# Optimization experiments

Hardware: AMD Instinct MI355X
Metric: run time of the kernel (lower is better)

Reference implementation:

```python
import jax, jax.numpy as jnp
from jax import lax
import numpy as np

D_MODEL = 1024
BATCH = 8
SEQ = 2048
DEPTH = 1

MIX_WIDTH = D_MODEL
HG_WIDTH = MIX_WIDTH // 2
HG_HEAD_DIM = 128
HG_HEADS = HG_WIDTH // HG_HEAD_DIM
GL_WIDTH = MIX_WIDTH - HG_WIDTH
GL_HEADS = 4
GL_DV = GL_WIDTH // GL_HEADS
GL_DK = GL_DV // 2
GL_QK = GL_HEADS * GL_DK
GATE_RANK = 16
GATE_TAU = 16.0
CHUNK = 16
N_GROUPS = 8
EXPERTS_PER_GROUP = 8
N_EXPERTS = N_GROUPS * EXPERTS_PER_GROUP
TOP_K = 2
D_EXPERT = D_MODEL // 2
MOE_BLOCK = 128
DEEPNORM_ALPHA = (2.0 * DEPTH) ** 0.25
DEEPNORM_BETA = (8.0 * DEPTH) ** -0.25
LN_EPS = 1e-5
IN_SPLITS = (HG_WIDTH, HG_WIDTH, HG_WIDTH, HG_WIDTH, GL_QK, GL_QK, GL_WIDTH, GATE_RANK, GL_WIDTH)
IN_COLS = sum(IN_SPLITS)


def layer_norm(x, g, b):
    xf = x.astype(jnp.float32)
    mu = jnp.mean(xf, -1, keepdims=True)
    var = jnp.mean(jnp.square(xf - mu), -1, keepdims=True)
    return ((xf - mu) * lax.rsqrt(var + LN_EPS) * g.astype(jnp.float32) + b.astype(jnp.float32)).astype(x.dtype)


def head_rms_norm(o, gain):
    B, T, H, dv = o.shape
    o = o * lax.rsqrt(jnp.mean(jnp.square(o), -1, keepdims=True) + LN_EPS)
    return o.reshape(B, T, H * dv) * gain.astype(jnp.float32)


def to_chunks(t):
    B, T, H, d = t.shape
    return t.reshape(B, T // CHUNK, CHUNK, H, d).transpose(0, 3, 1, 2, 4)


def chunk_gla(q, k, v, log_g):
    B, T, H, dk = q.shape
    dv = v.shape[-1]
    q, k, v, lg = [to_chunks(t.astype(jnp.float32)) for t in (q, k, v, log_g)]
    b = jnp.cumsum(lg, axis=3)
    b_last = b[..., -1:, :]
    causal = jnp.tril(jnp.ones((CHUNK, CHUNK), bool))[:, :, None]
    diff = b[..., :, None, :] - b[..., None, :, :]
    decay = jnp.exp(jnp.where(causal, diff, -jnp.inf))
    scores = jnp.einsum('bhntsk,bhnsk->bhnts', q[..., :, None, :] * decay, k)
    o_intra = jnp.einsum('bhnts,bhnsv->bhntv', scores, v)
    u = jnp.einsum('bhnsk,bhnsv->bhnkv', k * jnp.exp(b_last - b), v)
    g_chunk = jnp.exp(b_last[..., 0, :])

    def step(S, inp):
        g_n, u_n = inp
        return g_n[..., None] * S + u_n, S

    _, s_prev = lax.scan(step, jnp.zeros((B, H, dk, dv), jnp.float32),
                         (jnp.moveaxis(g_chunk, 2, 0), jnp.moveaxis(u, 2, 0)))
    s_prev = jnp.moveaxis(s_prev, 0, 2)
    o_inter = jnp.einsum('bhntk,bhnkv->bhntv', q * jnp.exp(b), s_prev)
    o = o_intra + o_inter
    return o.transpose(0, 2, 3, 1, 4).reshape(B, T, H, dv)


def hybrid_mixer(x, w_in, w_a2, b_a, lb, norm_h, norm_g, w_out):
    B, T, _ = x.shape
    split_at = [int(i) for i in np.cumsum(IN_SPLITS)[:-1]]
    hq, hf, hi, hg, gq, gk, gv, ga, gg = jnp.split(x @ w_in, split_at, axis=-1)

    f = lb + (1.0 - lb) * jax.nn.sigmoid(hf.astype(jnp.float32))
    o_h = chunk_gla((hq * HG_HEAD_DIM ** -0.5).reshape(B, T, HG_HEADS, HG_HEAD_DIM),
                    (1.0 - f).reshape(B, T, HG_HEADS, HG_HEAD_DIM),
                    hi.reshape(B, T, HG_HEADS, HG_HEAD_DIM),
                    jnp.log(f).reshape(B, T, HG_HEADS, HG_HEAD_DIM))
    o_h = head_rms_norm(o_h, norm_h) * jax.nn.silu(hg.astype(jnp.float32))

    log_a = jax.nn.log_sigmoid((ga @ w_a2 + b_a).astype(jnp.float32)) / GATE_TAU
    o_g = chunk_gla((gq * GL_DK ** -0.5).reshape(B, T, GL_HEADS, GL_DK),
                    gk.reshape(B, T, GL_HEADS, GL_DK),
                    gv.reshape(B, T, GL_HEADS, GL_DV),
                    log_a.reshape(B, T, GL_HEADS, GL_DK))
    o_g = head_rms_norm(o_g, norm_g) * jax.nn.silu(gg.astype(jnp.float32))

    o = jnp.concatenate([o_h, o_g], axis=-1).astype(x.dtype)
    return o @ w_out


def hierarchical_moe(x, w_group_router, w_expert_router, w_gate, w_up, w_down):
    B, T, D = x.shape
    n_tok = B * T
    xf = x.reshape(n_tok, D)
    p_group = jax.nn.softmax((xf @ w_group_router).astype(jnp.float32), axis=-1)
    p_top_group, g_idx = lax.top_k(p_group, 1)
    e_logits = (xf @ w_expert_router).astype(jnp.float32).reshape(n_tok, N_GROUPS, EXPERTS_PER_GROUP)
    e_logits = jnp.take_along_axis(e_logits, g_idx[:, :, None], axis=1)[:, 0]
    p_top, e_local = lax.top_k(jax.nn.softmax(e_logits, axis=-1), TOP_K)
    gates = p_top_group * p_top / jnp.sum(p_top, -1, keepdims=True)
    expert_id = g_idx * EXPERTS_PER_GROUP + e_local

    n_assign = n_tok * TOP_K
    flat_e = expert_id.reshape(-1)
    flat_tok = jnp.repeat(jnp.arange(n_tok, dtype=jnp.int32), TOP_K)
    flat_w = gates.reshape(-1)
    order = jnp.argsort(flat_e)
    sorted_e = flat_e[order]
    counts = jnp.bincount(flat_e, length=N_EXPERTS)
    starts = jnp.cumsum(counts) - counts
    padded = (counts + MOE_BLOCK - 1) // MOE_BLOCK * MOE_BLOCK
    padded_ends = jnp.cumsum(padded)
    padded_starts = padded_ends - padded
    dest = padded_starts[sorted_e] + jnp.arange(n_assign, dtype=jnp.int32) - starts[sorted_e]
    n_blocks = -(-n_assign // MOE_BLOCK) + N_EXPERTS
    n_slots = n_blocks * MOE_BLOCK
    slot_tok = jnp.full((n_slots,), n_tok, jnp.int32).at[dest].set(flat_tok[order])
    slot_w = jnp.zeros((n_slots,), jnp.float32).at[dest].set(flat_w[order])
    block_expert = jnp.minimum(
        jnp.searchsorted(padded_ends, jnp.arange(n_blocks, dtype=jnp.int32) * MOE_BLOCK, side='right'),
        N_EXPERTS - 1)
    x_pad = jnp.concatenate([xf, jnp.zeros((1, D), xf.dtype)], axis=0)
    xb = x_pad[slot_tok].reshape(n_blocks, MOE_BLOCK, D)

    def expert_block(args):
        xb_, e = args
        h = jax.nn.silu(xb_ @ w_gate[e]) * (xb_ @ w_up[e])
        return h @ w_down[e]

    yb = lax.map(expert_block, (xb, block_expert)).reshape(n_slots, D)
    y = jnp.zeros((n_tok + 1, D), jnp.float32).at[slot_tok].add(yb.astype(jnp.float32) * slot_w[:, None])
    return y[:n_tok].astype(x.dtype).reshape(B, T, D)


def setup_inputs(seed: int = 0) -> dict:
    key = jax.random.key(seed)
    ks = jax.random.split(key, 20)
    L = DEPTH
    f32 = jnp.float32

    def nrm(k, shape, scale):
        return jax.random.normal(k, shape, f32) * scale

    col_scale = jnp.concatenate([jnp.full((n,), DEEPNORM_BETA if i in (2, 6) else 1.0, f32)
                                 for i, n in enumerate(IN_SPLITS)])
    return {
        'x': nrm(ks[0], (BATCH, SEQ, D_MODEL), 1.0),
        'w_in': nrm(ks[1], (L, D_MODEL, IN_COLS), D_MODEL ** -0.5) * col_scale,
        'w_a2': nrm(ks[2], (L, GATE_RANK, GL_QK), GATE_RANK ** -0.5),
        'b_a': nrm(ks[3], (L, GL_QK), 0.1),
        'lb_logits': nrm(ks[4], (L + 1, HG_WIDTH), 0.5),
        'norm_h': 1.0 + nrm(ks[5], (L, HG_WIDTH), 0.02),
        'norm_g': 1.0 + nrm(ks[6], (L, GL_WIDTH), 0.02),
        'w_out': nrm(ks[7], (L, MIX_WIDTH, D_MODEL), MIX_WIDTH ** -0.5 * DEEPNORM_BETA),
        'ln1_g': 1.0 + nrm(ks[8], (L, D_MODEL), 0.02),
        'ln1_b': nrm(ks[9], (L, D_MODEL), 0.02),
        'w_group_router': nrm(ks[10], (L, D_MODEL, N_GROUPS), D_MODEL ** -0.5),
        'w_expert_router': nrm(ks[11], (L, D_MODEL, N_EXPERTS), D_MODEL ** -0.5),
        'w_gate': nrm(ks[12], (L, N_EXPERTS, D_MODEL, D_EXPERT), D_MODEL ** -0.5 * DEEPNORM_BETA),
        'w_up': nrm(ks[13], (L, N_EXPERTS, D_MODEL, D_EXPERT), D_MODEL ** -0.5 * DEEPNORM_BETA),
        'w_down': nrm(ks[14], (L, N_EXPERTS, D_EXPERT, D_MODEL), D_EXPERT ** -0.5 * DEEPNORM_BETA),
        'ln2_g': 1.0 + nrm(ks[15], (L, D_MODEL), 0.02),
        'ln2_b': nrm(ks[16], (L, D_MODEL), 0.02),
    }


def reference(x, w_in, w_a2, b_a, lb_logits, norm_h, norm_g, w_out, ln1_g, ln1_b,
              w_group_router, w_expert_router, w_gate, w_up, w_down, ln2_g, ln2_b):
    lb_all = jnp.cumsum(jax.nn.softmax(lb_logits.astype(jnp.float32), axis=0), axis=0)
    for l in range(DEPTH):
        h = hybrid_mixer(x, w_in[l], w_a2[l], b_a[l], lb_all[l], norm_h[l], norm_g[l], w_out[l])
        x = layer_norm(DEEPNORM_ALPHA * x + h, ln1_g[l], ln1_b[l])
        h = hierarchical_moe(x, w_group_router[l], w_expert_router[l], w_gate[l], w_up[l], w_down[l])
        x = layer_norm(DEEPNORM_ALPHA * x + h, ln2_g[l], ln2_b[l])
    return x
```

## Files before the change

kernel.hip:

```cpp
#include <hip/hip_runtime.h>
#include <hip/hip_cooperative_groups.h>
#include <cstdio>
namespace cg = cooperative_groups;

#ifndef SINGLE
#define SINGLE 1
#endif

typedef unsigned short u16;
typedef __attribute__((ext_vector_type(8))) short bf16x8;
typedef __attribute__((ext_vector_type(4))) short bf16x4;
typedef __attribute__((ext_vector_type(4))) float f32x4;
typedef __bf16 bf16x2_t __attribute__((ext_vector_type(2)));
typedef float f32x2_t __attribute__((ext_vector_type(2)));
typedef unsigned u32x4 __attribute__((ext_vector_type(4)));
typedef unsigned u32x2 __attribute__((ext_vector_type(2)));

constexpr int NTOK = 16384;
constexpr int SEQ = 2048;
constexpr int DM = 1024;
constexpr int INC = 3600;
constexpr int NEXP = 64;
constexpr int DEXP = 512;
constexpr int CAP = 32768;
// ... 136 lines not shown
        v[3] = pack2(rb[BBF ? 0 : 8 * j + 6], rb[BBF ? 0 : 8 * j + 7]);
        *(u32x4*)&Bs[bc * LDT + (((kh * 4 + j) ^ ((bc >> 1) & 7)) << 3)] = v;
      }
    }
  };

  gload(0);
  sstore(0);
  __syncthreads();
  int cur = 0;
  for (int k0 = 0; k0 < K; k0 += BK) {
    if (k0 + BK < K) gload(k0 + BK);
    const u16* As = As0 + cur * (GEMM_SMEM / 2);
    const u16* Bs = As + BM * LDT;
    {
      bf16x8 af[2][4], bfr[2][4];
#pragma unroll
      for (int ks = 0; ks < 2; ks++) {
#pragma unroll
        for (int mi = 0; mi < 4; mi++) af[ks][mi] = *(const bf16x8*)&As[(wm * 64 + mi * 16 + l15) * LDT + (((ks * 4 + kg) ^ swz) << 3)];
#pragma unroll
        for (int ni = 0; ni < 4; ni++) bfr[ks][ni] = *(const bf16x8*)&Bs[(wn * 64 + ni * 16 + l15) * LDT + (((ks * 4 + kg) ^ swz) << 3)];
      }
      __builtin_amdgcn_sched_barrier(0);
#pragma unroll
      for (int ks = 0; ks < 2; ks++)
#pragma unroll
        for (int mi = 0; mi < 4; mi++)
#pragma unroll
          for (int ni = 0; ni < 4; ni++)
            acc[mi][ni] = __builtin_amdgcn_mfma_f32_16x16x32_bf16(bfr[ks][ni], af[ks][mi], acc[mi][ni], 0, 0, 0);
      __builtin_amdgcn_sched_barrier(0);
    }
    if (k0 + BK < K) sstore(cur ^ 1);
    __syncthreads();
    cur ^= 1;
  }
  epi(acc, wm * 64 + l15, wn * 64 + kg * 4);
}


__device__ void transpose_tile(const float* W, int ld, int N, int k0, int n0, u16* WT, int K, char* smem) {
  u16* T = (u16*)smem;
  const int tid = threadIdx.x;
  __syncthreads();
  {
    const int r = tid >> 4, c4 = (tid & 15) * 4;
#pragma unroll
    for (int i = 0; i < 4; i++) {
      const int k = r + 16 * i;
      float4 v = make_float4(0.f, 0.f, 0.f, 0.f);
      if (n0 + c4 < N) v = *(const float4*)&W[(size_t)(k0 + k) * ld + n0 + c4];
      T[(c4 + 0) * 72 + k] = f2bf(v.x); T[(c4 + 1) * 72 + k] = f2bf(v.y);
      T[(c4 + 2) * 72 + k] = f2bf(v.z); T[(c4 + 3) * 72 + k] = f2bf(v.w);
    }
  }
  __syncthreads();
  {
    const int n = tid >> 2, seg = (tid & 3) * 16;
    if (n0 + n < N) {
      u32x4 a = *(const u32x4*)&T[n * 72 + seg], b = *(const u32x4*)&T[n * 72 + seg + 8];
      *(u32x4*)&WT[(size_t)(n0 + n) * K + k0 + seg] = a;
      *(u32x4*)&WT[(size_t)(n0 + n) * K + k0 + seg + 8] = b;
    }
  }
}
__device__ void phaseP0(const Params& p, char* smem) {
  if (blockIdx.x == 0 && threadIdx.x < 64) p.cnt[threadIdx.x] = 0;
  constexpr int NTI = 57 * 16, NTO = 16 * 16;
  for (int u = blockIdx.x; u < NTI + NTO; u += gridDim.x) {
    if (u < NTI) transpose_tile(p.w_in, INC, INC, (u % 16) * 64, (u / 16) * 64, p.WinT, DM, smem);
    else { const int v = u - NTI; transpose_tile(p.w_out, DM, DM, (v % 16) * 64, (v / 16) * 64, p.WoutT, DM, smem); }
  }
  const size_t n4 = (size_t)NTOK * DM / 4;
  for (size_t i = blockIdx.x * (size_t)256 + threadIdx.x; i < n4; i += (size_t)gridDim.x * 256) {
    float4 v = ((const float4*)p.x)[i];
    uint2 o; o.x = pack2(v.x, v.y); o.y = pack2(v.z, v.w);
    ((uint2*)p.XB)[i] = o;
  }
}

__device__ void phaseA(const Params& p, char* smem) {
  xcd_queue_run(p.bar + QW_BASE, 464, smem + 2 * GEMM_SMEM + 800, [&](int j, int q) {
    const int pj = j >> 1, odd = j & 1;
    int mt, nt;
    if (q < 384) { mt = q / 3; nt = 7 * pj + odd * 4 + q % 3; }
    else if (q < 448) { mt = odd * 64 + (q - 384); nt = 7 * pj + 3; }
    else { mt = 16 * j + (q - 448); nt = 28; }
    const int m0 = mt * 128, n0 = nt * 128;
    const u16* xa = p.XB + (size_t)m0 * DM;
    auto rowf = [&](int r) { return (const void*)(xa + (size_t)r * DM); };
    auto colf = [&](int c) { int n = n0 + c; if (n > INC - 1) n = INC - 1; return (const void*)(p.WinT + (size_t)n * DM); };
    auto epi = [&](f32x4 (&acc)[4][4], int mb, int nb) {
#pragma unroll
      for (int mi = 0; mi < 4; mi++)
#pragma unroll
        for (int ni = 0; ni < 4; ni++) {
          const int m = m0 + mb + mi * 16, n = n0 + nb + ni * 16;
          f32x4 v = acc[mi][ni];
          if (n >= INC) continue;
          if (n >= 512 && n < 1024) {
            const int c = n - 512;
            float lf[4], kf[4];
#pragma unroll
            for (int r = 0; r < 4; r++) {
              float lbv = sigmoidf(p.lb[c + r] - p.lb[512 + c + r]);
              float sg = sigmoidf(v[r]);
              float f = lbv + (1.f - lbv) * sg;
              lf[r] = __logf(f);
              kf[r] = (1.f - lbv) * (1.f - sg);
            }
            *(float4*)&p.LF[(size_t)m * 512 + c] = make_float4(lf[0], lf[1], lf[2], lf[3]);
            uint2 o; o.x = pack2(kf[0], kf[1]); o.y = pack2(kf[2], kf[3]);
            *(uint2*)&p.P[(size_t)m * INC + n] = o;
          } else if (n >= 3072 && n < 3088) {
            *(float4*)&p.GA[(size_t)m * 16 + (n - 3072)] = make_float4(v[0], v[1], v[2], v[3]);
          } else {
            if (n < 512) { v *= 0.08838834764831845f; }
            else if ((n >= 1536 && n < 2048) || n >= 3088) {
#pragma unroll
              for (int r = 0; r < 4; r++) v[r] = siluf(v[r]);
            } else if (n >= 2048 && n < 2304) { v *= 0.125f; }
            uint2 o; o.x = pack2(v[0], v[1]); o.y = pack2(v[2], v[3]);
            *(uint2*)&p.P[(size_t)m * INC + n] = o;
          }
        }
    };
    gemm_tile<true, true>(smem, DM, rowf, colf, INC, epi);
  });
}

__device__ __forceinline__ float dpp_scan_add(float x) {
  int xi;
  xi = __builtin_amdgcn_update_dpp(0, __float_as_int(x), 0x111, 0xf, 0xf, true); x += __int_as_float(xi);
  xi = __builtin_amdgcn_update_dpp(0, __float_as_int(x), 0x112, 0xf, 0xf, true); x += __int_as_float(xi);
  xi = __builtin_amdgcn_update_dpp(0, __float_as_int(x), 0x114, 0xf, 0xf, true); x += __int_as_float(xi);
  xi = __builtin_amdgcn_update_dpp(0, __float_as_int(x), 0x118, 0xf, 0xf, true); x += __int_as_float(xi);
  return x;
}


__device__ __forceinline__ float dpp_row_bcast15(float x) {
  return __int_as_float(__builtin_amdgcn_update_dpp(0, __float_as_int(x), 0x15F, 0xf, 0xf, false));
}
__device__ __forceinline__ float dpp_row_sum(float x) {
  x += __int_as_float(__builtin_amdgcn_update_dpp(0, __float_as_int(x), 0x128, 0xf, 0xf, false));
  x += __int_as_float(__builtin_amdgcn_update_dpp(0, __float_as_int(x), 0x124, 0xf, 0xf, false));
  x += __int_as_float(__builtin_amdgcn_update_dpp(0, __float_as_int(x), 0x122, 0xf, 0xf, false));
  x += __int_as_float(__builtin_amdgcn_update_dpp(0, __float_as_int(x), 0x121, 0xf, 0xf, false));
  return x;
}

#define STAGE() do { } while (0)
template <int DK, bool HG, int MODE>
__device__ void recur_unit(const Params& p, char* smem, int b, int h, char* img, int nstart, int nstep) {
  constexpr int IMG = (2 * 16 * (DK + 8) + DK * 20 + 128 * 20) * 2 + DK * 4;
  constexpr int NIM = (IMG + 4095) / 4096;
  constexpr int KPT = DK / 16;
  constexpr int NKS = DK / 32;
  constexpr int NKT = DK / 16;
  constexpr int LQ = DK + 8;
  u16* Qt = (u16*)smem;
  u16* Kt = Qt + 16 * LQ;
  u16* KhT = Kt + 16 * LQ;
  u16* VT = KhT + DK * 20;
  float* Gch = (float*)(VT + 128 * 20);
  float* SS = Gch + DK;
  float* Wa = SS + 64;
  u16* GT = (u16*)(smem + 20480);
  u16* OT = (u16*)(smem + 24832);

  const int tid = threadIdx.x, lane = tid & 63, w = tid >> 6, l15 = lane & 15, kg = lane >> 4;
  const int t = tid & 15, kgp = tid >> 4, k0 = kgp * KPT;
  const int qcol = HG ? (h * 128) : (2048 + h * 64);
  const int kcol = HG ? (512 + h * 128) : (2304 + h * 64);
  const int vcol = HG ? (1024 + h * 128) : (2560 + h * 128);
  const int gcol = HG ? (1536 + h * 128) : (3088 + h * 128);
  const int ocol = HG ? (h * 128) : (512 + h * 128);
  const float* gain = HG ? p.norm_h : p.norm_g;

  float ba[KPT];
  if (!HG && MODE == 1) {
    __syncthreads();
    for (int i = tid; i < 16 * 64; i += 256) Wa[i] = p.w_a2[(i >> 6) * 256 + h * 64 + (i & 63)];
#pragma unroll
    for (int i = 0; i < KPT; i++) ba[i] = p.b_a[h * 64 + k0 + i];
    __syncthreads();
  }
  const float g0 = gain[h * 128 + w * 32 + l15], g1 = gain[h * 128 + w * 32 + 16 + l15];

  f32x4 S[NKT][2];
#pragma unroll
  for (int i = 0; i < NKT; i++) { S[i][0] = f32x4{0, 0, 0, 0}; S[i][1] = f32x4{0, 0, 0, 0}; }

  float4 pl[4];
  uint4 pq, pk, pv;
  u16 psg[8];
  u32x4 imA[NIM], imB[NIM];
  u16 psgB[8];
  auto prefetch = [&](int n, u32x4 (&im)[NIM], u16 (&psg)[8]) {
    if (MODE == 2) {
      const char* src = img + (size_t)n * IMG;
#pragma unroll
      for (int i = 0; i < NIM; i++) if (tid * 16 + 4096 * i < IMG) im[i] = *(const u32x4*)(src + tid * 16 + 4096 * i);
      {
        const u32x4 g = *(const u32x4*)(p.P + ((size_t)b * SEQ + n * 16 + (tid >> 4)) * INC + gcol + (tid & 15) * 8);
        psg[0] = (u16)(g[0] & 0xffff); psg[1] = (u16)(g[0] >> 16); psg[2] = (u16)(g[1] & 0xffff); psg[3] = (u16)(g[1] >> 16);
        psg[4] = (u16)(g[2] & 0xffff); psg[5] = (u16)(g[2] >> 16); psg[6] = (u16)(g[3] & 0xffff); psg[7] = (u16)(g[3] >> 16);
      }
      return;
    }
    const size_t tok = (size_t)b * SEQ + n * 16 + t;
    const u16* prow = p.P + tok * INC;
    if (HG) {
      pl[0] = *(const float4*)&p.LF[tok * 512 + h * 128 + k0];
      pl[1] = *(const float4*)&p.LF[tok * 512 + h * 128 + k0 + 4];
      pq = *(const uint4*)&prow[qcol + k0];
      pk = *(const uint4*)&prow[kcol + k0];
    } else {
#pragma unroll
      for (int i = 0; i < 4; i++) pl[i] = *(const float4*)&p.GA[tok * 16 + 4 * i];
      uint2 a = *(const uint2*)&prow[qcol + k0];
      uint2 c = *(const uint2*)&prow[kcol + k0];
      pq.x = a.x; pq.y = a.y; pk.x = c.x; pk.y = c.y;
    }
    pv = *(const uint4*)&prow[vcol + kgp * 8];
  };

  constexpr int PFD = (MODE == 2) ? 2 : 1;
  auto step = [&](int n, u32x4 (&im)[NIM], u16 (&psg)[8]) {
    float sgate[8];
    if (MODE == 2) {
#pragma unroll
      for (int i = 0; i < NIM; i++) if (tid * 16 + 4096 * i < IMG) *(u32x4*)(smem + tid * 16 + 4096 * i) = im[i];
      {
        u32x4 g;
        g[0] = (unsigned)psg[0] | ((unsigned)psg[1] << 16); g[1] = (unsigned)psg[2] | ((unsigned)psg[3] << 16);
        g[2] = (unsigned)psg[4] | ((unsigned)psg[5] << 16); g[3] = (unsigned)psg[6] | ((unsigned)psg[7] << 16);
        *(u32x4*)&GT[(tid >> 4) * 136 + (tid & 15) * 8] = g;
      }
      __builtin_amdgcn_sched_barrier(0);
      if (n + PFD * nstep < SEQ / 16) prefetch(n + PFD * nstep, im, psg);
      __builtin_amdgcn_sched_barrier(0);
    } else {
    float lg[KPT], qv[KPT], kv[KPT];
    if (HG) {
      lg[0] = pl[0].x; lg[1] = pl[0].y; lg[2] = pl[0].z; lg[3] = pl[0].w;
      if (KPT > 4) { lg[4 % KPT] = pl[1].x; lg[5 % KPT] = pl[1].y; lg[6 % KPT] = pl[1].z; lg[7 % KPT] = pl[1].w; }
    } else {
      float ga[16] = {pl[0].x, pl[0].y, pl[0].z, pl[0].w, pl[1].x, pl[1].y, pl[1].z, pl[1].w,
                      pl[2].x, pl[2].y, pl[2].z, pl[2].w, pl[3].x, pl[3].y, pl[3].z, pl[3].w};
      float z[4] = {ba[0], ba[1], ba[2], ba[3]};
#pragma unroll
      for (int r = 0; r < 16; r++) {
        float4 wv = *(const float4*)&Wa[r * 64 + k0];
        z[0] += ga[r] * wv.x; z[1] += ga[r] * wv.y; z[2] += ga[r] * wv.z; z[3] += ga[r] * wv.w;
      }
#pragma unroll
      for (int i = 0; i < 4; i++) {
        float sp = fmaxf(-z[i], 0.f) + __logf(1.f + __expf(-fabsf(z[i])));
        lg[i] = -sp * (1.f / 16.f);
      }
    }
    {
      unsigned qq[4] = {pq.x, pq.y, pq.z, pq.w}, kk[4] = {pk.x, pk.y, pk.z, pk.w};
#pragma unroll
      for (int i = 0; i < KPT / 2; i++) {
        qv[2 * i] = bflo(qq[i]); qv[2 * i + 1] = bfhi(qq[i]);
        kv[2 * i] = bflo(kk[i]); kv[2 * i + 1] = bfhi(kk[i]);
      }
    }
    {
      unsigned vv[4] = {pv.x, pv.y, pv.z, pv.w};
#pragma unroll
      for (int i = 0; i < 4; i++) {
        VT[(kgp * 8 + 2 * i) * 20 + t] = (u16)(vv[i] & 0xffff);
        VT[(kgp * 8 + 2 * i + 1) * 20 + t] = (u16)(vv[i] >> 16);
      }
    }
    __builtin_amdgcn_sched_barrier(0);
    if (n + nstep < SEQ / 16) prefetch(n + nstep, im, psg);
    __builtin_amdgcn_sched_barrier(0);
    float qt[KPT], kt[KPT], kh[KPT];
#pragma unroll
    for (int i = 0; i < KPT; i++) {
      float bcum = dpp_scan_add(lg[i]);
      float bl = dpp_row_bcast15(bcum);
      qt[i] = qv[i] * __expf(bcum);
      kt[i] = kv[i] * __expf(-bcum);
      kh[i] = kv[i] * __expf(bl - bcum);
      if (t == 15) Gch[k0 + i] = __expf(bl);
      KhT[(k0 + i) * 20 + t] = f2bf(kh[i]);
    }
    if (KPT == 8) {
      uint4 a, c;
      a.x = pack2(qt[0], qt[1]); a.y = pack2(qt[2], qt[3]); a.z = pack2(qt[4 % KPT], qt[5 % KPT]); a.w = pack2(qt[6 % KPT], qt[7 % KPT]);
      c.x = pack2(kt[0], kt[1]); c.y = pack2(kt[2], kt[3]); c.z = pack2(kt[4 % KPT], kt[5 % KPT]); c.w = pack2(kt[6 % KPT], kt[7 % KPT]);
      *(uint4*)&Qt[t * LQ + k0] = a;
      *(uint4*)&Kt[t * LQ + k0] = c;
    } else {
      uint2 a, c;
      a.x = pack2(qt[0], qt[1]); a.y = pack2(qt[2], qt[3]);
      c.x = pack2(kt[0], kt[1]); c.y = pack2(kt[2], kt[3]);
      *(uint2*)&Qt[t * LQ + k0] = a;
      *(uint2*)&Kt[t * LQ + k0] = c;
    }
    }
    __syncthreads();
    if (MODE == 1) {
      char* dst = img + (size_t)n * IMG;
#pragma unroll
      for (int i = 0; i < NIM; i++) if (tid * 16 + 4096 * i < IMG) *(u32x4*)(dst + tid * 16 + 4096 * i) = *(const u32x4*)(smem + tid * 16 + 4096 * i);
      __syncthreads();
      return;
    }

    STAGE();
    f32x4 sc = f32x4{0, 0, 0, 0};
    bf16x8 qf[NKS];
#pragma unroll
    for (int st = 0; st < NKS; st++) {
      bf16x4 q0 = *(const bf16x4*)&Qt[l15 * LQ + 32 * st + kg * 4];
      bf16x4 q1 = *(const bf16x4*)&Qt[l15 * LQ + 32 * st + 16 + kg * 4];
      bf16x4 c0 = *(const bf16x4*)&Kt[l15 * LQ + 32 * st + kg * 4];
      bf16x4 c1 = *(const bf16x4*)&Kt[l15 * LQ + 32 * st + 16 + kg * 4];
      qf[st] = bf16x8{q0[0], q0[1], q0[2], q0[3], q1[0], q1[1], q1[2], q1[3]};
      bf16x8 kf = bf16x8{c0[0], c0[1], c0[2], c0[3], c1[0], c1[1], c1[2], c1[3]};
      sc = __builtin_amdgcn_mfma_f32_16x16x32_bf16(kf, qf[st], sc, 0, 0, 0);
    }
    STAGE();
#pragma unroll
    for (int r = 0; r < 4; r++) if (kg * 4 + r > l15) sc[r] = 0.f;
    bf16x4 pA;
    {
      unsigned a = pack2(sc[0], sc[1]), c = pack2(sc[2], sc[3]);
      pA = bf16x4{(short)(a & 0xffff), (short)(a >> 16), (short)(c & 0xffff), (short)(c >> 16)};
    }
    bf16x4 vf[2];
    f32x4 o[2], oin[2];
    bf16x8 sbv[2][NKS];
#pragma unroll
    for (int vt = 0; vt < 2; vt++) {
      vf[vt] = *(const bf16x4*)&VT[(w * 32 + vt * 16 + l15) * 20 + kg * 4];
#pragma unroll
      for (int st = 0; st < NKS; st++) {
        unsigned s0 = pack2(S[2 * st][vt][0], S[2 * st][vt][1]), s1 = pack2(S[2 * st][vt][2], S[2 * st][vt][3]);
        unsigned s2 = pack2(S[2 * st + 1][vt][0], S[2 * st + 1][vt][1]), s3 = pack2(S[2 * st + 1][vt][2], S[2 * st + 1][vt][3]);
        sbv[vt][st] = bf16x8{(short)(s0 & 0xffff), (short)(s0 >> 16), (short)(s1 & 0xffff), (short)(s1 >> 16),
                           (short)(s2 & 0xffff), (short)(s2 >> 16), (short)(s3 & 0xffff), (short)(s3 >> 16)};
      }
    }
    STAGE();
#pragma unroll
    for (int vt = 0; vt < 2; vt++) {
      o[vt] = __builtin_amdgcn_mfma_f32_16x16x16bf16_1k(pA, vf[vt], f32x4{0, 0, 0, 0}, 0, 0, 0);
      oin[vt] = f32x4{0, 0, 0, 0};
#pragma unroll
      for (int st = 0; st < NKS; st++) oin[vt] = __builtin_amdgcn_mfma_f32_16x16x32_bf16(qf[st], sbv[vt][st], oin[vt], 0, 0, 0);
    }
    STAGE();
    bf16x4 khf[NKT];
#pragma unroll
    for (int kt2 = 0; kt2 < NKT; kt2++) {
      khf[kt2] = *(const bf16x4*)&KhT[(16 * kt2 + l15) * 20 + kg * 4];
      float4 g4 = *(const float4*)&Gch[16 * kt2 + kg * 4];
      f32x4 gv = f32x4{g4.x, g4.y, g4.z, g4.w};
      S[kt2][0] *= gv; S[kt2][1] *= gv;
    }
    STAGE();
#pragma unroll
    for (int kt2 = 0; kt2 < NKT; kt2++) {
#pragma unroll
      for (int vt = 0; vt < 2; vt++)
        S[kt2][vt] = __builtin_amdgcn_mfma_f32_16x16x16bf16_1k(khf[kt2], vf[vt], S[kt2][vt], 0, 0, 0);
    }
    STAGE();
    float ss[4];
#pragma unroll
    for (int r = 0; r < 4; r++) {
      o[0][r] += oin[0][r]; o[1][r] += oin[1][r];
      float s = o[0][r] * o[0][r] + o[1][r] * o[1][r];
      s = dpp_row_sum(s);
      ss[r] = s;
    }
    if (l15 == 0) *(float4*)&SS[w * 16 + kg * 4] = make_float4(ss[0], ss[1], ss[2], ss[3]);
    __syncthreads();
    {
      float4 a0 = *(const float4*)&SS[0 * 16 + kg * 4], a1 = *(const float4*)&SS[1 * 16 + kg * 4];
      float4 a2 = *(const float4*)&SS[2 * 16 + kg * 4], a3 = *(const float4*)&SS[3 * 16 + kg * 4];
      float tot[4] = {a0.x + a1.x + a2.x + a3.x, a0.y + a1.y + a2.y + a3.y, a0.z + a1.z + a2.z + a3.z, a0.w + a1.w + a2.w + a3.w};
#pragma unroll
      for (int r = 0; r < 4; r++) {
        const float rstd = rsqrtf(tot[r] * (1.f / 128.f) + LN_EPS);
        const int li = (kg * 4 + r) * 136 + w * 32 + l15;
        sgate[r] = bf2f(GT[li]); sgate[4 + r] = bf2f(GT[li + 16]);
        OT[li] = f2bf(o[0][r] * rstd * g0 * sgate[r]);
        OT[li + 16] = f2bf(o[1][r] * rstd * g1 * sgate[4 + r]);
      }
    }
    __syncthreads();
    *(u32x4*)(p.O + ((size_t)b * SEQ + n * 16 + (tid >> 4)) * DM + ocol + (tid & 15) * 8) = *(const u32x4*)&OT[(tid >> 4) * 136 + (tid & 15) * 8];
  };
  if (MODE == 2) {
    prefetch(0, imA, psg);
    prefetch(1, imB, psgB);
    for (int n = 0; n < SEQ / 16; n += 2) { step(n, imA, psg); step(n + 1, imB, psgB); }
  } else {
    prefetch(nstart, imA, psg);
    for (int n = nstart; n < SEQ / 16; n += nstep) step(n, imA, psg);
  }
}

constexpr size_t IMGH_SZ = (2 * 16 * 136 + 128 * 20 + 128 * 20) * 2 + 128 * 4;
constexpr size_t IMGG_SZ = (2 * 16 * 72 + 64 * 20 + 128 * 20) * 2 + 64 * 4;
__device__ void phaseB0(const Params& p, char* smem) {
  const int nparts = gridDim.x >> 6;
  if ((int)blockIdx.x >= nparts * 64) return;
  const int u = blockIdx.x & 63, part = blockIdx.x >> 6;
  __syncthreads();
  if (u < 32) recur_unit<128, true, 1>(p, smem, u >> 2, u & 3, p.IMGH + (size_t)u * 128 * IMGH_SZ, part, nparts);
  else recur_unit<64, false, 1>(p, smem, (u - 32) >> 2, u & 3, p.IMGG + (size_t)(u - 32) * 128 * IMGG_SZ, part, nparts);
}
__device__ void phaseB(const Params& p, char* smem) {
  if (blockIdx.x >= 64) {
    const int nb = gridDim.x - 64;
    for (int u = blockIdx.x - 64; u < NEXP * 2 * 128; u += nb) {
      const int tile = u & 127, mat = (u >> 7) & 1, e = u >> 8;
      const float* W = (mat ? p.w_up : p.w_gate) + (size_t)e * DM * DEXP;
      u16* WT = (mat ? p.WuT : p.WgT) + (size_t)e * DEXP * DM;
      transpose_tile(W, DEXP, DEXP, (tile & 15) * 64, (tile >> 4) * 64, WT, DM, smem);
    }
    return;
  }
  for (int u = blockIdx.x; u < 64; u += gridDim.x) {
    __syncthreads();
    if (u < 32) recur_unit<128, true, 2>(p, smem, u >> 2, u & 3, p.IMGH + (size_t)u * 128 * IMGH_SZ, 0, 1);
    else recur_unit<64, false, 2>(p, smem, (u - 32) >> 2, u & 3, p.IMGG + (size_t)(u - 32) * 128 * IMGG_SZ, 0, 1);
  }
}

__device__ void phaseC(const Params& p, char* smem) {
  xcd_queue_run(p.bar + QW_BASE + 512, 128, smem + 2 * GEMM_SMEM + 800, [&](int j, int q) {
    const int mt = q, nt = j;
    const int m0 = mt * 128, n0 = nt * 128;
    auto rowf = [&](int r) { return (const void*)(p.O + (size_t)(m0 + r) * DM); };
    auto colf = [&](int c) { return (const void*)(p.WoutT + (size_t)(n0 + c) * DM); };
    auto epi = [&](f32x4 (&acc)[4][4], int mb, int nb) {
#pragma unroll
      for (int mi = 0; mi < 4; mi++)
#pragma unroll
        for (int ni = 0; ni < 4; ni++) {
          const size_t idx = (size_t)(m0 + mb + mi * 16) * DM + n0 + nb + ni * 16;
          float4 xv = *(const float4*)&p.x[idx];
          f32x4 v = acc[mi][ni];
          *(float4*)&p.Z[idx] = make_float4(ALPHA * xv.x + v[0], ALPHA * xv.y + v[1], ALPHA * xv.z + v[2], ALPHA * xv.w + v[3]);
        }
    };
    gemm_tile<true, true>(smem, DM, rowf, colf, DM, epi);
  });
}

__device__ __forceinline__ float wave_sum(float v) {
  v = dpp_row_sum(v);
  const int vi = __float_as_int(v);
  return (__int_as_float(__builtin_amdgcn_readlane(vi, 0)) + __int_as_float(__builtin_amdgcn_readlane(vi, 16))) +
         (__int_as_float(__builtin_amdgcn_readlane(vi, 32)) + __int_as_float(__builtin_amdgcn_readlane(vi, 48)));
}

__device__ __forceinline__ void ln_row(const float* zin, const float* g, const float* bb, int lane, float4 (&o)[4]) {
  float4 v[4];
  float s = 0.f;
#pragma unroll
  for (int i = 0; i < 4; i++) { v[i] = *(const float4*)&zin[lane * 4 + 256 * i]; s += v[i].x + v[i].y + v[i].z + v[i].w; }
  const float mu = wave_sum(s) * (1.f / 1024.f);
  float q = 0.f;
#pragma unroll
  for (int i = 0; i < 4; i++) {
    v[i].x -= mu; v[i].y -= mu; v[i].z -= mu; v[i].w -= mu;
    q += v[i].x * v[i].x + v[i].y * v[i].y + v[i].z * v[i].z + v[i].w * v[i].w;
  }
  const float rstd = rsqrtf(wave_sum(q) * (1.f / 1024.f) + LN_EPS);
#pragma unroll
  for (int i = 0; i < 4; i++) {
    float4 gg = *(const float4*)&g[lane * 4 + 256 * i], b4 = *(const float4*)&bb[lane * 4 + 256 * i];
    o[i] = make_float4(v[i].x * rstd * gg.x + b4.x, v[i].y * rstd * gg.y + b4.y, v[i].z * rstd * gg.z + b4.z, v[i].w * rstd * gg.w + b4.w);
  }
}

__device__ void phaseD(const Params& p, char* smem) {
  float* part = (float*)smem;
  float* logits = part + 4 * 16 * 80;
  const int tid = threadIdx.x, lane = tid & 63, w = tid >> 6, l15 = lane & 15, kg = lane >> 4;
  for (int g = blockIdx.x; g < NTOK / 16; g += gridDim.x) {
    const int row0 = g * 16;
    {
      float4 v[4][4];
#pragma unroll
      for (int i = 0; i < 4; i++)
#pragma unroll
        for (int j = 0; j < 4; j++) v[i][j] = *(const float4*)&p.Z[(size_t)(row0 + w * 4 + i) * DM + lane * 4 + 256 * j];
#pragma unroll
      for (int i = 0; i < 4; i++) {
        const int row = row0 + w * 4 + i;
        float s = 0.f;
#pragma unroll
        for (int j = 0; j < 4; j++) s += v[i][j].x + v[i][j].y + v[i][j].z + v[i][j].w;
        const float mu = wave_sum(s) * (1.f / 1024.f);
        float q = 0.f;
#pragma unroll
        for (int j = 0; j < 4; j++) {
          v[i][j].x -= mu; v[i][j].y -= mu; v[i][j].z -= mu; v[i][j].w -= mu;
          q += v[i][j].x * v[i][j].x + v[i][j].y * v[i][j].y + v[i][j].z * v[i][j].z + v[i][j].w * v[i][j].w;
        }
        const float rstd = rsqrtf(wave_sum(q) * (1.f / 1024.f) + LN_EPS);
#pragma unroll
        for (int j = 0; j < 4; j++) {
          const float4 gg = *(const float4*)&p.ln1_g[lane * 4 + 256 * j], b4 = *(const float4*)&p.ln1_b[lane * 4 + 256 * j];
          const float4 o = make_float4(v[i][j].x * rstd * gg.x + b4.x, v[i][j].y * rstd * gg.y + b4.y, v[i][j].z * rstd * gg.z + b4.z, v[i][j].w * rstd * gg.w + b4.w);
          *(float4*)&p.X1[(size_t)row * DM + lane * 4 + 256 * j] = o;
          uint2 h; h.x = pack2(o.x, o.y); h.y = pack2(o.z, o.w);
          *(uint2*)&p.X1B[(size_t)row * DM + lane * 4 + 256 * j] = h;
        }
      }
    }
    asm volatile("s_waitcnt vmcnt(0)" ::: "memory");
    __syncthreads();
    f32x4 acc[5];
#pragma unroll
    for (int i = 0; i < 5; i++) acc[i] = f32x4{0, 0, 0, 0};
    const float* xrow = p.X1 + (size_t)(row0 + l15) * DM + 256 * w + 4 * kg;
    struct RB { float4 a; float we[4][4]; float wg[4]; };
    auto rload = [&](int it, RB& r) {
      r.a = *(const float4*)&xrow[16 * it];
      const int kb = 256 * w + 16 * it + 4 * kg;
#pragma unroll
      for (int i = 0; i < 4; i++) {
        const float* we = p.w_er + (size_t)(kb + i) * 64 + l15;
#pragma unroll
        for (int nt = 0; nt < 4; nt++) r.we[i][nt] = we[16 * nt];
        r.wg[i] = (l15 < 8) ? p.w_gr[(size_t)(kb + i) * 8 + l15] : 0.f;
      }
    };
    auto rcomp = [&](const RB& r) {
      const float av[4] = {r.a.x, r.a.y, r.a.z, r.a.w};
#pragma unroll
      for (int i = 0; i < 4; i++) {
#pragma unroll
        for (int nt = 0; nt < 4; nt++) acc[nt] = __builtin_amdgcn_mfma_f32_16x16x4f32(av[i], r.we[i][nt], acc[nt], 0, 0, 0);
        acc[4] = __builtin_amdgcn_mfma_f32_16x16x4f32(av[i], r.wg[i], acc[4], 0, 0, 0);
      }
    };
    {
      RB r0, r1;
      rload(0, r0);
      for (int it = 0; it < 16; it += 2) {
        rload(it + 1, r1);
        rcomp(r0);
        if (it + 2 < 16) rload(it + 2, r0);
        rcomp(r1);
      }
    }
#pragma unroll
    for (int nt = 0; nt < 5; nt++)
#pragma unroll
      for (int r = 0; r < 4; r++) part[(w * 16 + kg * 4 + r) * 80 + nt * 16 + l15] = acc[nt][r];
    __syncthreads();
    for (int idx = tid; idx < 16 * 72; idx += 256) {
      const int r = idx / 72, c = idx % 72;
      logits[r * 72 + c] = part[(0 * 16 + r) * 80 + c] + part[(1 * 16 + r) * 80 + c] + part[(2 * 16 + r) * 80 + c] + part[(3 * 16 + r) * 80 + c];
    }
    __syncthreads();
    if (tid < 16) {
      const float* L = logits + tid * 72;
      const int tok = row0 + tid;
      float gm = L[64]; int gi = 0;
      for (int i = 1; i < 8; i++) if (L[64 + i] > gm) { gm = L[64 + i]; gi = i; }
      float gs = 0.f;
      for (int i = 0; i < 8; i++) gs += expf(L[64 + i] - gm);
      const float pg = 1.f / gs;
      const float* E = L + gi * 8;
      float em = E[0]; int i1 = 0;
      for (int i = 1; i < 8; i++) if (E[i] > em) { em = E[i]; i1 = i; }
      float e2 = -3.0e38f; int i2 = 0;
      for (int i = 0; i < 8; i++) if (i != i1 && E[i] > e2) { e2 = E[i]; i2 = i; }
      const float p1 = 1.f, p2 = expf(e2 - em);
      const float gt1 = pg * p1 / (p1 + p2), gt2 = pg * p2 / (p1 + p2);
      const int ex1 = gi * 8 + i1, ex2 = gi * 8 + i2;
      const int pos1 = atomicAdd(&p.cnt[ex1], 1);
      const int pos2 = atomicAdd(&p.cnt[ex2], 1);
      p.list_tok[ex1 * CAP + pos1] = tok; p.list_gate[ex1 * CAP + pos1] = gt1;
      p.list_tok[ex2 * CAP + pos2] = tok; p.list_gate[ex2 * CAP + pos2] = gt2;
      p.tok_e[tok * 2] = ex1; p.tok_e[tok * 2 + 1] = ex2;
      p.tok_pos[tok * 2] = pos1; p.tok_pos[tok * 2 + 1] = pos2;
    }
    __syncthreads();
  }
}

__device__ __forceinline__ void moe_prefix(const Params& p, int* s_off, int* s_rb) {
  __syncthreads();
  if (threadIdx.x == 0) {
    int o = 0, r = 0;
    for (int e = 0; e < NEXP; e++) {
      s_off[e] = o; s_rb[e] = r;
      int c = p.cnt[e];
      o += c; r += (c + 127) >> 7;
    }
    s_off[NEXP] = o; s_rb[NEXP] = r;
  }
  __syncthreads();
}

__device__ void phaseE1(const Params& p, char* smem) {
  int* s_off = (int*)(smem + 2 * GEMM_SMEM);
  int* s_rb = s_off + 72;
  moe_prefix(p, s_off, s_rb);
  xcd_queue_run(p.bar + QW_BASE + 1024, s_rb[NEXP], smem + 2 * GEMM_SMEM + 800, [&](int j, int q) {
    const int rbg = q, jt = j;
    int e = 0;
    while (s_rb[e + 1] <= rbg) e++;
    const int rb = rbg - s_rb[e];
    const int cnt = p.cnt[e];
    const int rows = min(128, cnt - rb * 128);
    const int* lt = p.list_tok + e * CAP + rb * 128;
    const int slot0 = s_off[e] + rb * 128;
    const int j0 = jt * 64;
    const u16* wg = p.WgT + (size_t)e * DEXP * DM;
    const u16* wu = p.WuT + (size_t)e * DEXP * DM;
    auto rowf = [&](int r) { int rr = r < rows ? r : 0; return (const void*)(p.X1B + (size_t)lt[rr] * DM); };
    auto colf = [&](int c) { return (const void*)(((c & 32) ? wu : wg) + (size_t)(j0 + (c >> 6) * 32 + (c & 31)) * DM); };
    auto epi = [&](f32x4 (&acc)[4][4], int mb, int nb) {
      const int wn = nb >> 6, kg4 = nb & 63;
#pragma unroll
      for (int mi = 0; mi < 4; mi++) {
        const int r = mb + mi * 16;
        if (r < rows) {
#pragma unroll
          for (int ni = 0; ni < 2; ni++) {
            f32x4 gv = acc[mi][ni], uv = acc[mi][ni + 2];
            uint2 o;
            o.x = pack2(siluf(gv[0]) * uv[0], siluf(gv[1]) * uv[1]);
            o.y = pack2(siluf(gv[2]) * uv[2], siluf(gv[3]) * uv[3]);
            *(uint2*)&p.H[(size_t)(slot0 + r) * DEXP + j0 + wn * 32 + ni * 16 + kg4] = o;
          }
        }
      }
    };
    gemm_tile<true, true>(smem, DM, rowf, colf, DEXP, epi);
  });
}

__device__ void phaseE2(const Params& p, char* smem) {
  int* s_off = (int*)(smem + 2 * GEMM_SMEM);
  int* s_rb = s_off + 72;
  moe_prefix(p, s_off, s_rb);
  xcd_queue_run(p.bar + QW_BASE + 1536, s_rb[NEXP], smem + 2 * GEMM_SMEM + 800, [&](int j, int q) {
    const int rbg = q, nt = j;
    int e = 0;
    while (s_rb[e + 1] <= rbg) e++;
    const int rb = rbg - s_rb[e];
    const int cnt = p.cnt[e];
    const int rows = min(128, cnt - rb * 128);
    const int slot0 = s_off[e] + rb * 128;
    const int n0 = nt * 128;
    const float* wd = p.w_down + (size_t)e * DEXP * DM;
    const float* lg = p.list_gate + e * CAP + rb * 128;
    auto rowf = [&](int r) { int rr = r < rows ? r : 0; return (const void*)(p.H + (size_t)(slot0 + rr) * DEXP); };
    auto colf = [&](int c) { return (const void*)(wd + n0 + c); };
    auto epi = [&](f32x4 (&acc)[4][4], int mb, int nb) {
#pragma unroll
      for (int mi = 0; mi < 4; mi++) {
        const int r = mb + mi * 16;
        if (r < rows) {
          const float gt = lg[r];
#pragma unroll
          for (int ni = 0; ni < 4; ni++) {
            f32x4 v = acc[mi][ni];
            uint2 o; o.x = pack2(gt * v[0], gt * v[1]); o.y = pack2(gt * v[2], gt * v[3]);
            *(uint2*)&p.Y[(size_t)(slot0 + r) * DM + n0 + nb + ni * 16] = o;
          }
        }
      }
    };
    gemm_tile<true, false>(smem, DEXP, rowf, colf, DM, epi);
  });
}

__device__ void phaseF(const Params& p, char* smem) {
  int* s_off = (int*)(smem + 2 * GEMM_SMEM);
  int* s_rb = s_off + 72;
  moe_prefix(p, s_off, s_rb);
  const int tid = threadIdx.x, lane = tid & 63, w = tid >> 6;
  for (int rp = blockIdx.x * 4 + w; rp < NTOK / 2; rp += gridDim.x * 4) {
    int sl[2][2];
#pragma unroll
    for (int h = 0; h < 2; h++) {
      const int row = rp * 2 + h;
      const int2 te = *(const int2*)&p.tok_e[row * 2], tp = *(const int2*)&p.tok_pos[row * 2];
      sl[h][0] = s_off[te.x] + tp.x;
      sl[h][1] = s_off[te.y] + tp.y;
    }
    float4 v[2][4];
#pragma unroll
    for (int h = 0; h < 2; h++) {
      const int row = rp * 2 + h;
#pragma unroll
      for (int i = 0; i < 4; i++) {
        const int c = lane * 4 + 256 * i;
        const float4 xv = *(const float4*)&p.X1[(size_t)row * DM + c];
        const uint2 ya = *(const uint2*)&p.Y[(size_t)sl[h][0] * DM + c];
        const uint2 yb = *(const uint2*)&p.Y[(size_t)sl[h][1] * DM + c];
        v[h][i].x = ALPHA * xv.x + (bflo(ya.x) + bflo(yb.x));
        v[h][i].y = ALPHA * xv.y + (bfhi(ya.x) + bfhi(yb.x));
        v[h][i].z = ALPHA * xv.z + (bflo(ya.y) + bflo(yb.y));
        v[h][i].w = ALPHA * xv.w + (bfhi(ya.y) + bfhi(yb.y));
      }
    }
#pragma unroll
    for (int h = 0; h < 2; h++) {
      const int row = rp * 2 + h;
      float s = 0.f;
#pragma unroll
      for (int i = 0; i < 4; i++) s += v[h][i].x + v[h][i].y + v[h][i].z + v[h][i].w;
      const float mu = wave_sum(s) * (1.f / 1024.f);
      float q = 0.f;
#pragma unroll
      for (int i = 0; i < 4; i++) {
        v[h][i].x -= mu; v[h][i].y -= mu; v[h][i].z -= mu; v[h][i].w -= mu;
        q += v[h][i].x * v[h][i].x + v[h][i].y * v[h][i].y + v[h][i].z * v[h][i].z + v[h][i].w * v[h][i].w;
      }
      const float rstd = rsqrtf(wave_sum(q) * (1.f / 1024.f) + LN_EPS);
#pragma unroll
      for (int i = 0; i < 4; i++) {
        const int c = lane * 4 + 256 * i;
        const float4 gg = *(const float4*)&p.ln2_g[c], b4 = *(const float4*)&p.ln2_b[c];
        *(float4*)&p.out[(size_t)row * DM + c] =
            make_float4(v[h][i].x * rstd * gg.x + b4.x, v[h][i].y * rstd * gg.y + b4.y, v[h][i].z * rstd * gg.z + b4.z, v[h][i].w * rstd * gg.w + b4.w);
      }
    }
  }
}


#define XB_TMO      128
#define XB_XCNT(j)  (256  + 64 * (j))
#define XB_XSUB(j)  (1280 + 64 * (j))
#define XB_XGEN(j)  (2304 + 64 * (j))
#define XB_TOP      3328
#define XB_TOPGEN   3392
#define XCD_BAR_WORDS 3456
#define XB_SPIN_CAP (1u << 18)
#define LAS __attribute__((address_space(3)))
__device__ __forceinline__ unsigned xb_ld(unsigned* p)              { return __hip_atomic_load(p, __ATOMIC_RELAXED, __HIP_MEMORY_SCOPE_AGENT); }
__device__ __forceinline__ unsigned xb_add(unsigned* p, unsigned v) { return __hip_atomic_fetch_add(p, v, __ATOMIC_RELAXED, __HIP_MEMORY_SCOPE_AGENT); }
__device__ __forceinline__ unsigned xb_xcc_id() { return (unsigned)__builtin_amdgcn_s_getreg((3 << 11) | 20) & 0xFu; }
#define XB_SPIN(cond, bar) do { unsigned _sp = 0; while (cond) { __builtin_amdgcn_s_sleep(1); \
    if ((++_sp & 255u) == 0u) { if (xb_ld(&(bar)[XB_TMO])) break; if (_sp > XB_SPIN_CAP) { atomicAdd(&(bar)[XB_TMO], 1u); break; } } } } while (0)
struct XcdBarrier { unsigned* bar; unsigned x; volatile LAS unsigned* st; };
__device__ __forceinline__ XcdBarrier xcd_barrier_post(unsigned* bar, volatile LAS unsigned* st) {
  XcdBarrier b; b.bar = bar; b.x = xb_xcc_id(); b.st = st;
  if (threadIdx.x == 0) (void)xb_add(&bar[XB_XCNT(b.x)], 1u);
  return b;
}
__device__ __forceinline__ void xcd_barrier_complete(unsigned* bar, unsigned x, unsigned& nloc, unsigned& nx) {
  const unsigned G = gridDim.x * gridDim.y * gridDim.z;
  unsigned sum, cnt, mine, sp = 0u;
  for (;;) {
    sum = 0u; cnt = 0u; mine = 0u;
#pragma unroll
    for (unsigned j = 0; j < 16; ++j) { const unsigned c = xb_ld(&bar[XB_XCNT(j)]); sum += c; cnt += (c > 0u) ? 1u : 0u; mine = (j == x) ? c : mine; }
    if (sum == G) break;
    __builtin_amdgcn_s_sleep(1);
    if ((++sp & 255u) == 0u) { if (xb_ld(&bar[XB_TMO])) break; if (sp > XB_SPIN_CAP) { atomicAdd(&bar[XB_TMO], 1u); break; } }
  }
  nloc = mine > 0u ? mine : 1u; nx = cnt > 0u ? cnt : 1u;
}
__device__ __forceinline__ void xcd_barrier(const XcdBarrier& b) {
  asm volatile("s_waitcnt vmcnt(0)" ::: "memory");
  __syncthreads();
  if (threadIdx.x == 0) {
    unsigned* bar = b.bar;
    __builtin_amdgcn_s_waitcnt(0);
    unsigned nloc = b.st[0], nx = b.st[1];
    if (nloc == 0u) { xcd_barrier_complete(bar, b.x, nloc, nx); b.st[0] = nloc; b.st[1] = nx; }
    const unsigned old = xb_add(&bar[XB_XSUB(b.x)], 1u);
    const unsigned gen = old / nloc;
    if (old + 1u == (gen + 1u) * nloc) {
      __builtin_amdgcn_fence(__ATOMIC_RELEASE, "agent");
      asm volatile("s_waitcnt vmcnt(0)" ::: "memory");
      const unsigned og = xb_add(&bar[XB_TOP], 1u);
      const unsigned tg = og / nx;
      if (og + 1u == (tg + 1u) * nx) xb_add(&bar[XB_TOPGEN], 1u);
      else XB_SPIN(xb_ld(&bar[XB_TOPGEN]) == tg, bar);
      __builtin_amdgcn_fence(__ATOMIC_ACQUIRE, "agent");
      xb_add(&bar[XB_XGEN(b.x)], 1u);
      asm volatile("s_waitcnt vmcnt(0)" ::: "memory");
    } else {
      XB_SPIN(xb_ld(&bar[XB_XGEN(b.x)]) == gen, bar);
      __builtin_amdgcn_fence(__ATOMIC_ACQUIRE, "agent");
      asm volatile("s_waitcnt vmcnt(0)" ::: "memory");
    }
  }
  __syncthreads();
}

constexpr int AUX_OFF = 2 * GEMM_SMEM;
constexpr int SMEM_BYTES = AUX_OFF + 1024;

#if SINGLE
__global__ void __launch_bounds__(256, 2) fwd_megakernel(Params p) {
  extern __shared__ __attribute__((aligned(16))) char smem[];
  cg::grid_group grid = cg::this_grid();
  volatile LAS unsigned* st = (volatile LAS unsigned*)(smem + AUX_OFF + 768);
  if (threadIdx.x < 2) st[threadIdx.x] = 0u;
  __syncthreads();
  XcdBarrier xb = xcd_barrier_post(p.bar, st);
  if (p.use_cg) grid.sync();
  phaseP0(p, smem);
  xcd_barrier(xb);
  phaseA(p, smem);
  xcd_barrier(xb);
  phaseB0(p, smem);
  xcd_barrier(xb);
  phaseB(p, smem);
  xcd_barrier(xb);
  phaseC(p, smem);
  xcd_barrier(xb);
  phaseD(p, smem);
  xcd_barrier(xb);
  phaseE1(p, smem);
  xcd_barrier(xb);
  phaseE2(p, smem);
  xcd_barrier(xb);
  phaseF(p, smem);
}
#else
#define PHASE_KERNEL(NAME, FN)                                             \
  __global__ void __launch_bounds__(256, 2) NAME(Params p) {                  \
    __shared__ __attribute__((aligned(16))) char smem[SMEM_BYTES];         \
    FN(p, smem);                                                           \
  }
PHASE_KERNEL(kA, phaseA)
PHASE_KERNEL(kB, phaseB)
PHASE_KERNEL(kC, phaseC)
PHASE_KERNEL(kD, phaseD)
PHASE_KERNEL(kE1, phaseE1)
PHASE_KERNEL(kE2, phaseE2)
PHASE_KERNEL(kF, phaseF)
#endif

extern "C" void kernel_launch(void* const* d_in, const int* in_sizes, int n_in, void* d_out, int out_size,
                              void* d_ws, size_t ws_size, hipStream_t stream) {
  Params p{};
  p.x = (const float*)d_in[0];
  p.w_in = (const float*)d_in[1];
  p.w_a2 = (const float*)d_in[2];
  p.b_a = (const float*)d_in[3];
  p.lb = (const float*)d_in[4];
  p.norm_h = (const float*)d_in[5];
  p.norm_g = (const float*)d_in[6];
  p.w_out = (const float*)d_in[7];
  p.ln1_g = (const float*)d_in[8];
  p.ln1_b = (const float*)d_in[9];
  p.w_gr = (const float*)d_in[10];
  p.w_er = (const float*)d_in[11];
  p.w_gate = (const float*)d_in[12];
  p.w_up = (const float*)d_in[13];
  p.w_down = (const float*)d_in[14];
  p.ln2_g = (const float*)d_in[15];
  p.ln2_b = (const float*)d_in[16];
  p.out = (float*)d_out;
  char* ws = (char*)d_ws;
  size_t off = 0;
  auto take = [&](size_t bytes) { char* r = ws + off; off += (bytes + 255) & ~(size_t)255; return r; };
  p.P = (u16*)take((size_t)NTOK * INC * 2);
  p.LF = (float*)take((size_t)NTOK * 512 * 4);
  p.GA = (float*)take((size_t)NTOK * 16 * 4);
  p.Z = (float*)take((size_t)NTOK * DM * 4);
  p.O = (u16*)take((size_t)NTOK * DM * 2);
  p.X1 = (float*)take((size_t)NTOK * DM * 4);
  p.X1B = (u16*)take((size_t)NTOK * DM * 2);
  p.cnt = (int*)take(256);
  p.tok_e = (int*)take((size_t)NTOK * 2 * 4);
  p.tok_pos = (int*)take((size_t)NTOK * 2 * 4);
  p.list_tok = (int*)take((size_t)NEXP * CAP * 4);
  p.list_gate = (float*)take((size_t)NEXP * CAP * 4);
  p.bar = (unsigned*)take((XCD_BAR_WORDS + 2048) * 4);
  p.XB = p.O;
  p.WgT = (u16*)take((size_t)NEXP * DEXP * DM * 2);
  p.WuT = (u16*)take((size_t)NEXP * DEXP * DM * 2);
  p.IMGH = (char*)p.X1;
  p.IMGG = (char*)p.Z;
  p.WinT = (u16*)take((size_t)INC * DM * 2);
  p.WoutT = (u16*)take((size_t)DM * DM * 2);
  p.use_cg = 0; p.pad_ = 0;
  p.H = p.P;
  p.Y = p.P + (size_t)32768 * DEXP;

#if SINGLE
  static int grid_blocks = 0;
  if (!grid_blocks) {
    int dev = 0, cus = 0, per_cu = 0;
    hipGetDevice(&dev);
    hipDeviceGetAttribute(&cus, hipDeviceAttributeMultiprocessorCount, dev);
    if (hipFuncSetAttribute((const void*)fwd_megakernel, hipFuncAttributeMaxDynamicSharedMemorySize, SMEM_BYTES) != hipSuccess)
      fprintf(stderr, "hipFuncSetAttribute failed\n");
    hipOccupancyMaxActiveBlocksPerMultiprocessor(&per_cu, fwd_megakernel, 256, SMEM_BYTES);
    if (per_cu > 2) per_cu = 2;
    grid_blocks = cus * per_cu;
  }
  hipMemsetAsync(p.bar, 0, (XCD_BAR_WORDS + 2048) * 4, stream);
  void* args[] = {&p};
  hipError_t e = hipLaunchCooperativeKernel((void*)fwd_megakernel, dim3(grid_blocks), dim3(256), args, SMEM_BYTES, stream);
  if (e != hipSuccess) fprintf(stderr, "cooperative launch failed: %s (grid %d)\n", hipGetErrorString(e), grid_blocks);
#else
  const int G = 512;
  kA<<<G, 256, 0, stream>>>(p);
  kB<<<64, 256, 0, stream>>>(p);
  kC<<<G, 256, 0, stream>>>(p);
  kD<<<G, 256, 0, stream>>>(p);
  kE1<<<G, 256, 0, stream>>>(p);
  kE2<<<G, 256, 0, stream>>>(p);
  kF<<<G, 256, 0, stream>>>(p);
#endif
}
```

Before: 1.035 ms.

## Overlap first half of output projection GEMM with second half of recurrence

Inserts a grid-wide barrier midway through the sequential chunk recurrence. Once the first half of the output rows is ready, the spare blocks doing weight transposes stop and run the output-projection GEMM on those rows, writing them to a scratch buffer (LF). The rest of the GEMM runs after the phase barrier, and phase D reads rows from either LF or Z by row index. This hides part of the GEMM behind the latency-bound recurrence, at the cost of an extra barrier inside the critical recurrence loop and reuse of the LF buffer.

```diff
diff --git a/kernel.hip b/kernel.hip
--- a/kernel.hip
+++ b/kernel.hip
@@ -312,6 +312,8 @@
 }
 
 #define STAGE() do { } while (0)
+__device__ void mid_barrier(const Params& p, char* smem);
+__device__ void phaseC(const Params& p, char* smem, int which);
 template <int DK, bool HG, int MODE>
 __device__ void recur_unit(const Params& p, char* smem, int b, int h, char* img, int nstart, int nstep) {
   constexpr int IMG = (2 * 16 * (DK + 8) + DK * 20 + 128 * 20) * 2 + DK * 4;
@@ -564,7 +566,10 @@
   if (MODE == 2) {
     prefetch(0, imA, psg);
     prefetch(1, imB, psgB);
-    for (int n = 0; n < SEQ / 16; n += 2) { step(n, imA, psg); step(n + 1, imB, psgB); }
+    for (int n = 0; n < SEQ / 16; n += 2) {
+      if (n == SEQ / 32) mid_barrier(p, smem);
+      step(n, imA, psg); step(n + 1, imB, psgB);
+    }
   } else {
     prefetch(nstart, imA, psg);
     for (int n = nstart; n < SEQ / 16; n += nstep) step(n, imA, psg);
@@ -584,12 +589,18 @@
 __device__ void phaseB(const Params& p, char* smem) {
   if (blockIdx.x >= 64) {
     const int nb = gridDim.x - 64;
-    for (int u = blockIdx.x - 64; u < NEXP * 2 * 128; u += nb) {
+    constexpr int NCV = NEXP * 2 * 128, NCV1 = 5632;
+    auto conv = [&](int u) {
       const int tile = u & 127, mat = (u >> 7) & 1, e = u >> 8;
       const float* W = (mat ? p.w_up : p.w_gate) + (size_t)e * DM * DEXP;
       u16* WT = (mat ? p.WuT : p.WgT) + (size_t)e * DEXP * DM;
       transpose_tile(W, DEXP, DEXP, (tile & 15) * 64, (tile >> 4) * 64, WT, DM, smem);
-    }
+    };
+    int u = blockIdx.x - 64;
+    for (; u < NCV1; u += nb) conv(u);
+    mid_barrier(p, smem);
+    phaseC(p, smem, 0);
+    for (; u < NCV; u += nb) conv(u);
     return;
   }
   for (int u = blockIdx.x; u < 64; u += gridDim.x) {
@@ -599,9 +610,10 @@
   }
 }
 
-__device__ void phaseC(const Params& p, char* smem) {
-  xcd_queue_run(p.bar + QW_BASE + 512, 128, smem + 2 * GEMM_SMEM + 800, [&](int j, int q) {
-    const int mt = q, nt = j;
+__device__ void phaseC(const Params& p, char* smem, int which) {
+  for (int half = 0; half <= which; half++)
+  xcd_queue_run(p.bar + QW_BASE + 512 + 32 * half, 64, smem + 2 * GEMM_SMEM + 800, [&](int j, int q) {
+    const int mt = (q >> 3) * 16 + half * 8 + (q & 7), nt = j;
     const int m0 = mt * 128, n0 = nt * 128;
     auto rowf = [&](int r) { return (const void*)(p.O + (size_t)(m0 + r) * DM); };
     auto colf = [&](int c) { return (const void*)(p.WoutT + (size_t)(n0 + c) * DM); };
@@ -610,10 +622,12 @@
       for (int mi = 0; mi < 4; mi++)
 #pragma unroll
         for (int ni = 0; ni < 4; ni++) {
-          const size_t idx = (size_t)(m0 + mb + mi * 16) * DM + n0 + nb + ni * 16;
+          const int m = m0 + mb + mi * 16;
+          const size_t idx = (size_t)m * DM + n0 + nb + ni * 16;
           float4 xv = *(const float4*)&p.x[idx];
           f32x4 v = acc[mi][ni];
-          *(float4*)&p.Z[idx] = make_float4(ALPHA * xv.x + v[0], ALPHA * xv.y + v[1], ALPHA * xv.z + v[2], ALPHA * xv.w + v[3]);
+          float* zp = (half == 0) ? (p.LF + ((size_t)((m >> 11) * 1024 + (m & 1023))) * DM + n0 + nb + ni * 16) : (p.Z + idx);
+          *(float4*)zp = make_float4(ALPHA * xv.x + v[0], ALPHA * xv.y + v[1], ALPHA * xv.z + v[2], ALPHA * xv.w + v[3]);
         }
     };
     gemm_tile<true, true>(smem, DM, rowf, colf, DM, epi);
@@ -658,7 +672,11 @@
 #pragma unroll
       for (int i = 0; i < 4; i++)
 #pragma unroll
-        for (int j = 0; j < 4; j++) v[i][j] = *(const float4*)&p.Z[(size_t)(row0 + w * 4 + i) * DM + lane * 4 + 256 * j];
+        for (int j = 0; j < 4; j++) {
+          const int row = row0 + w * 4 + i;
+          const float* zr = (row & 1024) ? (p.Z + (size_t)row * DM) : (p.LF + ((size_t)((row >> 11) * 1024 + (row & 1023))) * DM);
+          v[i][j] = *(const float4*)&zr[lane * 4 + 256 * j];
+        }
 #pragma unroll
       for (int i = 0; i < 4; i++) {
         const int row = row0 + w * 4 + i;
@@ -964,6 +982,10 @@
   __syncthreads();
 }
 
+__device__ void mid_barrier(const Params& p, char* smem) {
+  XcdBarrier b; b.bar = p.bar; b.x = xb_xcc_id(); b.st = (volatile LAS unsigned*)(smem + 2 * GEMM_SMEM + 768);
+  xcd_barrier(b);
+}
 constexpr int AUX_OFF = 2 * GEMM_SMEM;
 constexpr int SMEM_BYTES = AUX_OFF + 1024;
 
@@ -984,7 +1006,7 @@
   xcd_barrier(xb);
   phaseB(p, smem);
   xcd_barrier(xb);
-  phaseC(p, smem);
+  phaseC(p, smem, 1);
   xcd_barrier(xb);
   phaseD(p, smem);
   xcd_barrier(xb);
```

After: 1.004 ms. 3.1% less time.
